# Kernel optimization log

Measured on AMD Instinct MI355X. Metric: run time of the kernel, lower is better.

## Reference

```python
"""Hybrid interleaved decoder trunk: 4 layers alternating a causal Conformer convolution module (even layers) and a causal multi-scale pooling mixer (odd layers).
Each layer is macaron style: x += 1/2 SwiGLU(RMSNorm(x)); x += Mixer(RMSNorm(x)); x += 1/2 SwiGLU(RMSNorm(x)). A final RMSNorm closes the trunk.
Input x: (BATCH, SEQ, D_MODEL) float32. Output: (BATCH, SEQ, D_MODEL).
"""
import jax, jax.numpy as jnp
from jax import lax

D_MODEL = 1024
BATCH = 8
SEQ = 2048
DEPTH = 4

D_FF = 2816
CONV_WIDTH = 31
POOL_WINDOWS = (2, 4, 8, 16)
N_POOL_GROUPS = len(POOL_WINDOWS)
POOL_GROUP = D_MODEL // N_POOL_GROUPS
N_MIXERS = 2
N_CONV_LAYERS = (DEPTH + 1) // 2
N_POOL_LAYERS = DEPTH // 2
EPS = 1e-6


def rms_norm(x, g):
    xf = x.astype(jnp.float32)
    y = xf * lax.rsqrt(jnp.mean(xf * xf, axis=-1, keepdims=True) + EPS)
    return (y * g.astype(jnp.float32)).astype(x.dtype)


def layer_norm(x, g, b):
    xf = x.astype(jnp.float32)
    mu = jnp.mean(xf, axis=-1, keepdims=True)
    xc = xf - mu
    var = jnp.mean(xc * xc, axis=-1, keepdims=True)
    y = xc * lax.rsqrt(var + EPS) * g.astype(jnp.float32) + b.astype(jnp.float32)
    return y.astype(x.dtype)


def swiglu(h, w_gate, w_up, w_down):
    return (jax.nn.silu(h @ w_gate) * (h @ w_up)) @ w_down


def conv_module(h, w_in, b_in, dw, dw_b, ln_g, ln_b, w_out, b_out):
    """Causal Conformer convolution module. h: (B, T, D)."""
    u = h @ w_in + b_in
    a, gate = jnp.split(u, 2, axis=-1)
    v = a * jax.nn.sigmoid(gate)
    rhs = dw[:, None, :].astype(v.dtype)
    v = lax.conv_general_dilated(
        v, rhs, window_strides=(1,), padding=[(CONV_WIDTH - 1, 0)],
        dimension_numbers=("NWC", "WIO", "NWC"), feature_group_count=D_MODEL)
    v = v + dw_b
    v = layer_norm(v, ln_g, ln_b)
    v = jax.nn.silu(v)
    return v @ w_out + b_out


def pool_mixer(h, w_groups, scale):
    """Causal multi-scale pooling mixer. h: (B, T, D); w_groups: (G, Dg, Dg); scale: (D,)."""
    T = h.shape[1]
    hf = h.astype(jnp.float32)
    csum = jnp.cumsum(hf, axis=1)
    t_idx = jnp.arange(T)
    outs = []
    for g, w in enumerate(POOL_WINDOWS):
        sl = slice(g * POOL_GROUP, (g + 1) * POOL_GROUP)
        c = csum[:, :, sl]
        lagged = jnp.pad(c[:, :T - w], ((0, 0), (w, 0), (0, 0)))
        cnt = jnp.minimum(t_idx + 1, w).astype(jnp.float32)[None, :, None]
        pooled = (c - lagged) / cnt - hf[:, :, sl]
        outs.append(jnp.einsum("btc,cd->btd", pooled.astype(h.dtype), w_groups[g]))
    return jnp.concatenate(outs, axis=-1) * scale


def setup_inputs(seed: int = 0) -> dict:
    key = jax.random.key(seed)
    ks = jax.random.split(key, 20)
    f32 = jnp.float32
    D, F, K, Dg = D_MODEL, D_FF, CONV_WIDTH, POOL_GROUP
    nrm = lambda k, shape, s: jax.random.normal(k, shape, f32) * s
    x = jax.random.normal(ks[0], (BATCH, SEQ, D), f32)
    ffn_norm = 1.0 + nrm(ks[1], (DEPTH, 2, D), 0.02)
    ffn_w_gate = nrm(ks[2], (DEPTH, 2, D, F), D ** -0.5)
    ffn_w_up = nrm(ks[3], (DEPTH, 2, D, F), D ** -0.5)
    ffn_w_down = nrm(ks[4], (DEPTH, 2, F, D), F ** -0.5)
    mix_norm = 1.0 + nrm(ks[5], (DEPTH, D), 0.02)
    conv_w_in = nrm(ks[6], (N_CONV_LAYERS, D, 2 * D), D ** -0.5)
    conv_b_in = nrm(ks[7], (N_CONV_LAYERS, 2 * D), 0.02)
    conv_dw = nrm(ks[8], (N_CONV_LAYERS, K, D), K ** -0.5)
    conv_dw_b = nrm(ks[9], (N_CONV_LAYERS, D), 0.02)
    conv_ln_g = 1.0 + nrm(ks[10], (N_CONV_LAYERS, D), 0.02)
    conv_ln_b = nrm(ks[11], (N_CONV_LAYERS, D), 0.02)
    conv_w_out = nrm(ks[12], (N_CONV_LAYERS, D, D), D ** -0.5)
    conv_b_out = nrm(ks[13], (N_CONV_LAYERS, D), 0.02)
    pool_w = nrm(ks[14], (N_POOL_LAYERS, N_POOL_GROUPS, Dg, Dg), Dg ** -0.5)
    pool_scale = 1.0 + nrm(ks[15], (N_POOL_LAYERS, D), 0.02)
    final_norm = 1.0 + nrm(ks[16], (D,), 0.02)
    return {"x": x, "ffn_norm": ffn_norm, "ffn_w_gate": ffn_w_gate, "ffn_w_up": ffn_w_up,
            "ffn_w_down": ffn_w_down, "mix_norm": mix_norm, "conv_w_in": conv_w_in,
            "conv_b_in": conv_b_in, "conv_dw": conv_dw, "conv_dw_b": conv_dw_b,
            "conv_ln_g": conv_ln_g, "conv_ln_b": conv_ln_b, "conv_w_out": conv_w_out,
            "conv_b_out": conv_b_out, "pool_w": pool_w, "pool_scale": pool_scale,
            "final_norm": final_norm}


def reference(x, ffn_norm, ffn_w_gate, ffn_w_up, ffn_w_down, mix_norm, conv_w_in,
              conv_b_in, conv_dw, conv_dw_b, conv_ln_g, conv_ln_b, conv_w_out,
              conv_b_out, pool_w, pool_scale, final_norm):
    for i in range(DEPTH):
        x = x + 0.5 * swiglu(rms_norm(x, ffn_norm[i, 0]), ffn_w_gate[i, 0],
                             ffn_w_up[i, 0], ffn_w_down[i, 0])
        h = rms_norm(x, mix_norm[i])
        j = i // N_MIXERS
        if i % N_MIXERS == 0:
            x = x + conv_module(h, conv_w_in[j], conv_b_in[j], conv_dw[j], conv_dw_b[j],
                                conv_ln_g[j], conv_ln_b[j], conv_w_out[j], conv_b_out[j])
        else:
            x = x + pool_mixer(h, pool_w[j], pool_scale[j])
        x = x + 0.5 * swiglu(rms_norm(x, ffn_norm[i, 1]), ffn_w_gate[i, 1],
                             ffn_w_up[i, 1], ffn_w_down[i, 1])
    return rms_norm(x, final_norm)
```

## Files before the change

kernel.hip:

```cpp
#include <hip/hip_runtime.h>
#include <hip/hip_cooperative_groups.h>
#include <cstdio>
#include <cstdint>
namespace cg = cooperative_groups;

#ifndef PROBE_MASK
#define PROBE_MASK 0
#endif
#ifndef MK_PER_PHASE
#define MK_PER_PHASE 0
#endif

#define GAS __attribute__((address_space(1)))
#define LAS __attribute__((address_space(3)))
typedef unsigned short bf16_t;
typedef short bf16x8 __attribute__((ext_vector_type(8)));
typedef float f32x4 __attribute__((ext_vector_type(4)));
typedef float f32x2 __attribute__((ext_vector_type(2)));
typedef unsigned u32x4 __attribute__((ext_vector_type(4)));
typedef unsigned u32x2 __attribute__((ext_vector_type(2)));

constexpr int D = 1024, FF = 2816, BATCH = 8, SEQ = 2048, M = BATCH * SEQ, DEPTH = 4, CONVW = 31;
constexpr float EPS = 1e-6f;
constexpr int NWAVES = 8;
// ... 77 lines not shown
                for (int n = 0; n < 2; ++n)
#pragma unroll
                    for (int jp = 0; jp < 2; ++jp) {
                        const f32x2 g = (f32x2){acc[ai][0][m][n][2 * jp], acc[ai][0][m][n][2 * jp + 1]}, up = (f32x2){acc[ai][1][m][n][2 * jp], acc[ai][1][m][n][2 * jp + 1]};
                        const f32x2 t = g * c1;
                        f32x2 e; e.x = __builtin_amdgcn_exp2f(t.x); e.y = __builtin_amdgcn_exp2f(t.y);
                        const f32x2 d = e + 1.0f;
                        f32x2 q; q.x = __builtin_amdgcn_rcpf(d.x); q.y = __builtin_amdgcn_rcpf(d.y);
                        h[2 * n + jp] = (g * up) * (q * r2);
                    }
                u32x4 w; w.x = cvt_pk_bf16(h[0].x, h[0].y); w.y = cvt_pk_bf16(h[1].x, h[1].y); w.z = cvt_pk_bf16(h[2].x, h[2].y); w.w = cvt_pk_bf16(h[3].x, h[3].y);
                *(u32x4*)(H + (size_t)(row0 + ai * HALF + m * 16) * ldh + col0) = w;
            }
        }
    }
};
struct EpiGLU {
    bf16_t* V; const float* ssq; const float* bias;
    __device__ __forceinline__ void prefetch(const Unit& u, int wr, int lane, float (&pre)[2]) const {
        const int rb = u.pm * BM + wr * 64 + lane;
        pre[0] = ssq[rb]; pre[1] = ssq[rb + HALF];
    }
    __device__ __forceinline__ void operator()(const f32x4 (&acc)[2][2][4][2], const Unit& u, int wr, int wc, int fr, int fq, const float (&pre)[2]) const {
        const int row0 = u.pm * BM + wr * 64 + fr, col0 = u.pn * HALF + wc * 32 + 8 * fq;
        f32x4 ba[2], bg[2];
#pragma unroll
        for (int n = 0; n < 2; ++n) { ba[n] = *(const f32x4*)(bias + col0 + 4 * n); bg[n] = *(const f32x4*)(bias + D + col0 + 4 * n); }
#pragma unroll
        for (int ai = 0; ai < 2; ++ai) {
            const float rl = __builtin_amdgcn_rsqf(pre[ai] * (1.0f / D) + EPS);
#pragma unroll
            for (int m = 0; m < 4; ++m) {
                const float r = __shfl(rl, m * 16 + fr);
                float h[8];
#pragma unroll
                for (int n = 0; n < 2; ++n)
#pragma unroll
                    for (int j = 0; j < 4; ++j) { const float a = acc[ai][0][m][n][j] * r + ba[n][j], g = acc[ai][1][m][n][j] * r + bg[n][j]; h[4 * n + j] = a * fast_sigmoid(g); }
                u32x4 w; w.x = cvt_pk_bf16(h[0], h[1]); w.y = cvt_pk_bf16(h[2], h[3]); w.z = cvt_pk_bf16(h[4], h[5]); w.w = cvt_pk_bf16(h[6], h[7]);
                *(u32x4*)(V + (size_t)(row0 + ai * HALF + m * 16) * D + col0) = w;
            }
        }
    }
};
struct EpiResid {
    const float* base; float* out; bf16_t* xb; const float* bias; float* ssq_out;
    __device__ __forceinline__ void prefetch(const Unit&, int, int, float (&pre)[2]) const { pre[0] = 0.f; pre[1] = 0.f; }
    __device__ __forceinline__ void operator()(const f32x4 (&acc)[2][2][4][2], const Unit& u, int wr, int wc, int fr, int fq, const float (&)[2]) const {
        const int row0 = u.pm * BM + wr * 64 + fr, col0 = u.pn * BM + wc * 32 + 8 * fq;
        f32x4 bv[2][2];
#pragma unroll
        for (int bj = 0; bj < 2; ++bj)
#pragma unroll
            for (int n = 0; n < 2; ++n) bv[bj][n] = bias ? *(const f32x4*)(bias + col0 + bj * HALF + 4 * n) : (f32x4){0.f, 0.f, 0.f, 0.f};
#pragma unroll
        for (int ai = 0; ai < 2; ++ai)
#pragma unroll
            for (int mp = 0; mp < 4; mp += 4) {
                f32x4 b[4][2][2];
#pragma unroll
                for (int mm = 0; mm < 4; ++mm)
#pragma unroll
                    for (int bj = 0; bj < 2; ++bj) { const size_t off = (size_t)(row0 + ai * HALF + (mp + mm) * 16) * D + col0 + bj * HALF;
                        b[mm][bj][0] = *(const f32x4*)(base + off); b[mm][bj][1] = *(const f32x4*)(base + off + 4); }
#pragma unroll
                for (int mm = 0; mm < 4; ++mm) {
                    const int m = mp + mm; const int row = row0 + ai * HALF + m * 16; const size_t off = (size_t)row * D + col0; float s = 0.f;
#pragma unroll
                    for (int bj = 0; bj < 2; ++bj) {
                        const f32x4 v0 = b[mm][bj][0] + acc[ai][bj][m][0] + bv[bj][0], v1 = b[mm][bj][1] + acc[ai][bj][m][1] + bv[bj][1];
                        *(f32x4*)(out + off + bj * HALF) = v0; *(f32x4*)(out + off + bj * HALF + 4) = v1;
                        u32x4 w; w.x = cvt_pk_bf16(v0[0], v0[1]); w.y = cvt_pk_bf16(v0[2], v0[3]); w.z = cvt_pk_bf16(v1[0], v1[1]); w.w = cvt_pk_bf16(v1[2], v1[3]);
// ... 36 lines not shown
                }
                asm volatile("" ::: "memory");
            }
        asm volatile("s_waitcnt vmcnt(0)" ::: "memory");
        unsigned* cnt = pcnt + 64 * u.pm;
        if ((threadIdx.x & 63) == 0) (void)__hip_atomic_fetch_add(cnt, 1u, __ATOMIC_RELAXED, __HIP_MEMORY_SCOPE_AGENT);
        { unsigned sp = 0;
          while ((unsigned)__builtin_amdgcn_readfirstlane((int)__hip_atomic_load(cnt, __ATOMIC_RELAXED, __HIP_MEMORY_SCOPE_AGENT)) < 32u) { __builtin_amdgcn_s_sleep(1);
              if ((++sp & 255u) == 0u) { if (__hip_atomic_load(tmo, __ATOMIC_RELAXED, __HIP_MEMORY_SCOPE_AGENT)) break; if (sp > (1u << 18)) { atomicAdd(tmo, 1u); break; } } } }
        f32x4 gv[2][2];
#pragma unroll
        for (int bj = 0; bj < 2; ++bj)
#pragma unroll
            for (int n = 0; n < 2; ++n) gv[bj][n] = *(const f32x4*)(gain + col0 + bj * HALF + 4 * n);
        float rs[2][4];
#pragma unroll
        for (int ai = 0; ai < 2; ++ai)
#pragma unroll
            for (int m = 0; m < 4; ++m) rs[ai][m] = __hip_atomic_load(ssq_out + row0 + ai * HALF + m * 16, __ATOMIC_RELAXED, __HIP_MEMORY_SCOPE_AGENT);
#pragma unroll
        for (int ai = 0; ai < 2; ++ai)
#pragma unroll
            for (int m = 0; m < 4; ++m) {
                const float r = __builtin_amdgcn_rsqf(rs[ai][m] * (1.0f / D) + EPS); const size_t off = (size_t)(row0 + ai * HALF + m * 16) * D + col0;
#pragma unroll
                for (int bj = 0; bj < 2; ++bj) {
                    __builtin_nontemporal_store(acc[ai][bj][m][0] * r * gv[bj][0], (f32x4*)(out + off + bj * HALF));
                    __builtin_nontemporal_store(acc[ai][bj][m][1] * r * gv[bj][1], (f32x4*)(out + off + bj * HALF + 4));
                }
            }
    }
};

template <class Epi, bool ALIGN_EPI, bool SP2 = false>
__device__ __forceinline__ void gemm_phase(LAS unsigned char* lds, const Gemm g, const StaticOrder& S, const Epi& E, const int tid) {
    const int wid = __builtin_amdgcn_readfirstlane(tid >> 6), lane = tid & 63, wr = wid >> 2, wc = wid & 3, fr = lane & 15, fq = lane >> 4;
    const int K = g.K, nt = K / BK;
    unsigned voffA[2], voffB[2];
#pragma unroll
    for (int i = 0; i < 2; ++i) { int R, C; stage_rc(tid * 16 + i * 8192, R, C); const int Rb = (R & ~31) + perm32(R & 31);
        voffA[i] = (unsigned)(R * g.lda + C) * 2u; voffB[i] = (unsigned)(Rb * g.ldb + C) * 2u; }
    const size_t kstep = (size_t)(BK * 2);
    const size_t hstepA = (size_t)HALF * g.lda * 2, hstepB = (size_t)HALF * g.ldb * 2;
    const size_t tstepA = 2 * hstepA, tstepB = 2 * hstepB;
    const unsigned ldsw = (unsigned)wid * 1024u;
    const int aoff = lds_byte(wr * 64 + fr, fq * 8), boff = lds_byte(wc * 32 + fr, fq * 8);
#define PG8_SA(b, h) (((b) * 2 + (h)) * HTB)
#define PG8_SB(b, h) ((4 + (b) * 2 + (h)) * HTB)
#define PG8_STAGE(bufoff, gbase, voff) do { _Pragma("unroll") for (int _i = 0; _i < 2; ++_i) \
        __builtin_amdgcn_global_load_lds((const unsigned*)((const char*)(gbase) + (voff)[_i]), (LAS unsigned*)(lds + (bufoff) + ldsw + _i * 8192), 16, 0, 0); } while (0)
#define PG8_LDA(dst, b, h) do { _Pragma("unroll") for (int m = 0; m < 4; ++m) _Pragma("unroll") for (int k = 0; k < 2; ++k) dst[m][k] = *(const LAS bf16x8*)(lds + PG8_SA(b, h) + aoff + m * 2048 + k * 1024); } while (0)
#define PG8_LDB(dst, b, h) do { _Pragma("unroll") for (int n = 0; n < 2; ++n) _Pragma("unroll") for (int k = 0; k < 2; ++k) dst[n][k] = *(const LAS bf16x8*)(lds + PG8_SB(b, h) + boff + n * 2048 + k * 1024); } while (0)
#define PG8_MMA(ai, bj, At, Bt) do { __builtin_amdgcn_s_setprio(1); _Pragma("unroll") for (int m = 0; m < 4; ++m) _Pragma("unroll") for (int n = 0; n < 2; ++n) _Pragma("unroll") for (int k = 0; k < 2; ++k) \
        acc[ai][bj][m][n] = __builtin_amdgcn_mfma_f32_16x16x32_bf16(Bt[n][k], At[m][k], acc[ai][bj][m][n], 0, 0, 0); __builtin_amdgcn_s_setprio(0); } while (0)
#define PG8_WAIT_V(n) asm volatile("s_waitcnt vmcnt(" #n ")" ::: "memory")
#define PG8_WAIT_L(n) asm volatile("s_waitcnt lgkmcnt(" #n ")" ::: "memory")
#define PG8_BAR __builtin_amdgcn_s_barrier()
#define PG8_SCHED __builtin_amdgcn_sched_barrier(0)
    Unit cur, nxt; int ui = 0;
    if (!S.next(0, cur)) return;
    f32x4 acc[2][2][4][2];
#pragma unroll
    for (int a = 0; a < 2; ++a)
#pragma unroll
        for (int b = 0; b < 2; ++b)
#pragma unroll
            for (int m = 0; m < 4; ++m)
#pragma unroll
                for (int n = 0; n < 2; ++n) acc[a][b][m][n] = (f32x4){0.f, 0.f, 0.f, 0.f};
    bf16x8 At[4][2], B0[2][2], B1[2][2];
    float pre[2]; E.prefetch(cur, wr, lane, pre);
    const char* cA = (const char*)g.A + (size_t)cur.pm * tstepA + (size_t)cur.pn * g.a_pn_bytes + (cur.half == 2 ? hstepA : (size_t)0); const char* cB = (const char*)g.Bt + (size_t)cur.pn * tstepB;
    if constexpr (SP2) {
    PG8_STAGE(PG8_SB(0, 0), cB, voffB); PG8_STAGE(PG8_SB(0, 1), cB + hstepB, voffB); PG8_STAGE(PG8_SA(0, 0), cA, voffA); PG8_STAGE(PG8_SA(0, 1), cA + hstepA, voffA);
    if (wr == 1) PG8_BAR;
    PG8_WAIT_V(2); PG8_BAR;
    PG8_STAGE(PG8_SB(1, 0), cB + kstep, voffB); PG8_STAGE(PG8_SA(1, 0), cA + kstep, voffA); PG8_STAGE(PG8_SB(1, 1), cB + hstepB + kstep, voffB);
    PG8_WAIT_V(6); PG8_BAR;
    } else {
    PG8_STAGE(PG8_SB(0, 0), cB, voffB); PG8_STAGE(PG8_SA(0, 0), cA, voffA); PG8_STAGE(PG8_SB(0, 1), cB + hstepB, voffB); PG8_STAGE(PG8_SA(0, 1), cA + hstepA, voffA);
    if (wr == 1) PG8_BAR;
    PG8_WAIT_V(4); PG8_BAR;
    PG8_STAGE(PG8_SB(1, 0), cB + kstep, voffB); PG8_STAGE(PG8_SA(1, 0), cA + kstep, voffA); PG8_STAGE(PG8_SB(1, 1), cB + hstepB + kstep, voffB);
    PG8_WAIT_V(6); PG8_BAR;
    }
    for (;;) {
        const bool has_next = S.next(ui + 1, nxt);
        const char* nA = has_next ? (const char*)g.A + (size_t)nxt.pm * tstepA + (size_t)nxt.pn * g.a_pn_bytes + (nxt.half == 2 ? hstepA : (size_t)0) : cA;
        const bool full = (cur.half == 0); const char* nB = has_next ? (const char*)g.Bt + (size_t)nxt.pn * tstepB : cB;
        for (int t = 0; t < nt; t += 2) {
            const bool last = (t == nt - 2);
            const char* a1 = cA + (size_t)(t + 1) * kstep;
            const char* a2 = last ? nA : cA + (size_t)(t + 2) * kstep; const char* b2 = last ? nB : cB + (size_t)(t + 2) * kstep;
            const char* a3 = a2 + kstep; const char* b3 = b2 + kstep;
            if constexpr (SP2) {
            PG8_LDB(B0, 0, 0); PG8_LDB(B1, 0, 1); PG8_SCHED; PG8_LDA(At, 0, 0); PG8_STAGE(PG8_SA(1, 1), a1 + hstepA, voffA);
            PG8_WAIT_V(8); PG8_WAIT_L(0); PG8_BAR; PG8_MMA(0, 0, At, B0); PG8_MMA(0, 1, At, B1); PG8_BAR; PG8_SCHED;
            if (full) PG8_LDA(At, 0, 1); PG8_STAGE(PG8_SB(0, 0), b2, voffB); PG8_STAGE(PG8_SB(0, 1), b2 + hstepB, voffB); PG8_STAGE(PG8_SA(0, 0), a2, voffA);
            PG8_WAIT_V(8); PG8_WAIT_L(0); PG8_BAR; if (full) { PG8_MMA(1, 0, At, B0); PG8_MMA(1, 1, At, B1); } PG8_BAR; PG8_SCHED;
            PG8_LDB(B0, 1, 0); PG8_LDB(B1, 1, 1); PG8_SCHED; PG8_LDA(At, 1, 0); PG8_STAGE(PG8_SA(0, 1), a2 + hstepA, voffA);
            PG8_WAIT_V(8); PG8_WAIT_L(0); PG8_BAR; PG8_MMA(0, 0, At, B0); PG8_MMA(0, 1, At, B1); PG8_BAR; PG8_SCHED;
            if (full) PG8_LDA(At, 1, 1); PG8_STAGE(PG8_SB(1, 0), b3, voffB); PG8_STAGE(PG8_SB(1, 1), b3 + hstepB, voffB); PG8_STAGE(PG8_SA(1, 0), a3, voffA);
            PG8_WAIT_V(8); PG8_WAIT_L(0); PG8_BAR; if (full) { PG8_MMA(1, 0, At, B0); PG8_MMA(1, 1, At, B1); } PG8_BAR; PG8_SCHED;
            } else {
            PG8_LDB(B0, 0, 0); PG8_SCHED; PG8_LDA(At, 0, 0); PG8_STAGE(PG8_SA(1, 1), a1 + hstepA, voffA);
            PG8_WAIT_L(8); PG8_BAR; PG8_WAIT_L(0); PG8_MMA(0, 0, At, B0); PG8_BAR; PG8_SCHED;
            PG8_LDB(B1, 0, 1); PG8_STAGE(PG8_SB(0, 0), b2, voffB);
            PG8_BAR; PG8_WAIT_L(0); PG8_MMA(0, 1, At, B1); PG8_BAR;
            if (full) PG8_LDA(At, 0, 1); PG8_STAGE(PG8_SA(0, 0), a2, voffA);
            PG8_BAR; PG8_WAIT_L(0); if (full) PG8_MMA(1, 0, At, B0); PG8_BAR; PG8_SCHED;
            PG8_STAGE(PG8_SB(0, 1), b2 + hstepB, voffB);
            PG8_WAIT_V(6); PG8_BAR; if (full) PG8_MMA(1, 1, At, B1); PG8_BAR;
            PG8_LDB(B0, 1, 0); PG8_SCHED; PG8_LDA(At, 1, 0); PG8_STAGE(PG8_SA(0, 1), a2 + hstepA, voffA);
            PG8_WAIT_L(8); PG8_BAR; PG8_WAIT_L(0); PG8_MMA(0, 0, At, B0); PG8_BAR; PG8_SCHED;
            PG8_LDB(B1, 1, 1); PG8_STAGE(PG8_SB(1, 0), b3, voffB);
            PG8_BAR; PG8_WAIT_L(0); PG8_MMA(0, 1, At, B1); PG8_BAR;
            if (full) PG8_LDA(At, 1, 1); PG8_STAGE(PG8_SA(1, 0), a3, voffA);
            PG8_BAR; PG8_WAIT_L(0); if (full) PG8_MMA(1, 0, At, B0); PG8_BAR; PG8_SCHED;
            PG8_STAGE(PG8_SB(1, 1), b3 + hstepB, voffB);
            PG8_WAIT_V(6); PG8_BAR; if (full) PG8_MMA(1, 1, At, B1); PG8_BAR;
            }
        }
        if constexpr (ALIGN_EPI) { if (wr == 0) PG8_BAR; }
        E(acc, cur, wr, wc, fr, fq, pre);
        if (!has_next) break;
        E.prefetch(nxt, wr, lane, pre);
#pragma unroll
        for (int a = 0; a < 2; ++a)
#pragma unroll
            for (int b = 0; b < 2; ++b)
#pragma unroll
                for (int m = 0; m < 4; ++m)
#pragma unroll
                    for (int n = 0; n < 2; ++n) acc[a][b][m][n] = (f32x4){0.f, 0.f, 0.f, 0.f};
        cur = nxt; cA = nA; cB = nB; ++ui;
        if constexpr (ALIGN_EPI) { if (wr == 1) PG8_BAR; }
    }
    PG8_WAIT_V(0);
    if constexpr (!ALIGN_EPI) { if (wr == 0) PG8_BAR; }
    PG8_BAR;
#undef PG8_SA
#undef PG8_SB
#undef PG8_STAGE
#undef PG8_LDA
#undef PG8_LDB
#undef PG8_MMA
#undef PG8_WAIT_V
#undef PG8_WAIT_L
#undef PG8_BAR
#undef PG8_SCHED
}
}

#define XB_TMO      128
#define XB_XCNT(j)  (256  + 64 * (j))
#define XB_XSUB(j)  (1280 + 64 * (j))
#define XB_XGEN(j)  (2304 + 64 * (j))
#define XB_TOP      3328
#define XB_TOPGEN   3392
#define XCD_BAR_WORDS 3456
#define XB_SPIN_CAP (1u << 18)
__device__ __forceinline__ unsigned xb_ld(unsigned* p)              { return __hip_atomic_load(p, __ATOMIC_RELAXED, __HIP_MEMORY_SCOPE_AGENT); }
__device__ __forceinline__ unsigned xb_add(unsigned* p, unsigned v) { return __hip_atomic_fetch_add(p, v, __ATOMIC_RELAXED, __HIP_MEMORY_SCOPE_AGENT); }
__device__ __forceinline__ unsigned xb_xcc_id() { return (unsigned)__builtin_amdgcn_s_getreg((3 << 11) | 20) & 0xFu; }
#define XB_SPIN(cond, bar) do { unsigned _sp = 0; while (cond) { __builtin_amdgcn_s_sleep(1); \
    if ((++_sp & 255u) == 0u) { if (xb_ld(&(bar)[XB_TMO])) break; if (_sp > XB_SPIN_CAP) { atomicAdd(&(bar)[XB_TMO], 1u); break; } } } } while (0)
struct XcdBarrier { unsigned* bar; unsigned x; volatile LAS unsigned* st; };
__device__ __forceinline__ XcdBarrier xcd_barrier_post(unsigned* bar, volatile LAS unsigned* st) {
    XcdBarrier b; b.bar = bar; b.x = xb_xcc_id(); b.st = st;
    if (threadIdx.x == 0) (void)xb_add(&bar[XB_XCNT(b.x)], 1u);
    return b;
}
__device__ __forceinline__ void xcd_barrier_complete(unsigned* bar, unsigned x, unsigned& nloc, unsigned& nx) {
    const unsigned G = gridDim.x * gridDim.y * gridDim.z;
    unsigned sum, cnt, mine, sp = 0u;
    for (;;) {
        sum = 0u; cnt = 0u; mine = 0u;
#pragma unroll
        for (unsigned j = 0; j < 16; ++j) { const unsigned c = xb_ld(&bar[XB_XCNT(j)]); sum += c; cnt += (c > 0u) ? 1u : 0u; mine = (j == x) ? c : mine; }
        if (sum == G) break;
        __builtin_amdgcn_s_sleep(1);
        if ((++sp & 255u) == 0u) { if (xb_ld(&bar[XB_TMO])) break; if (sp > XB_SPIN_CAP) { atomicAdd(&bar[XB_TMO], 1u); break; } }
    }
    nloc = mine > 0u ? mine : 1u; nx = cnt > 0u ? cnt : 1u;
}
__device__ __forceinline__ void xcd_barrier(const XcdBarrier& b) {
    asm volatile("s_waitcnt vmcnt(0)" ::: "memory");
    __syncthreads();
    if (threadIdx.x == 0) {
        unsigned* bar = b.bar;
        __builtin_amdgcn_s_waitcnt(0);
        unsigned nloc = b.st[0], nx = b.st[1];
        if (nloc == 0u) { xcd_barrier_complete(bar, b.x, nloc, nx); b.st[0] = nloc; b.st[1] = nx; }
        const unsigned old = xb_add(&bar[XB_XSUB(b.x)], 1u);
        const unsigned gen = old / nloc;
        if (old + 1u == (gen + 1u) * nloc) {
            __builtin_amdgcn_fence(__ATOMIC_RELEASE, "agent");
            asm volatile("s_waitcnt vmcnt(0)" ::: "memory");
            const unsigned og = xb_add(&bar[XB_TOP], 1u);
            const unsigned tg = og / nx;
            if (og + 1u == (tg + 1u) * nx) xb_add(&bar[XB_TOPGEN], 1u);
            else XB_SPIN(xb_ld(&bar[XB_TOPGEN]) == tg, bar);
            __builtin_amdgcn_fence(__ATOMIC_ACQUIRE, "agent");
            xb_add(&bar[XB_XGEN(b.x)], 1u);
            asm volatile("s_waitcnt vmcnt(0)" ::: "memory");
        } else {
            XB_SPIN(xb_ld(&bar[XB_XGEN(b.x)]) == gen, bar);
            __builtin_amdgcn_fence(__ATOMIC_ACQUIRE, "agent");
            asm volatile("s_waitcnt vmcnt(0)" ::: "memory");
        }
    }
    __syncthreads();
}

constexpr int CW_GMASK = 512, CW_GCNT = 1024, CW_GTMO = 2048, CW_PCNT = 8192;
__device__ __forceinline__ void group_barrier(unsigned* ctl, int grp, unsigned target) {
    asm volatile("s_waitcnt vmcnt(0)" ::: "memory");
    __syncthreads();
    if (threadIdx.x == 0) {
        __builtin_amdgcn_s_waitcnt(0);
        unsigned* cnt = ctl + CW_GCNT + 64 * grp;
        (void)xb_add(cnt, 1u);
        unsigned sp = 0;
        while (xb_ld(cnt) < target) { __builtin_amdgcn_s_sleep(1);
            if ((++sp & 255u) == 0u) { if (xb_ld(ctl + CW_GTMO)) break; if (sp > XB_SPIN_CAP) { atomicAdd(ctl + CW_GTMO, 1u); break; } } }
        __builtin_amdgcn_fence(__ATOMIC_ACQUIRE, "agent");
        asm volatile("s_waitcnt vmcnt(0)" ::: "memory");
    }
    __syncthreads();
}

struct Args { const float* in[17]; float* out; unsigned char* ws; int ph_lo, ph_hi; };

__device__ __forceinline__ void p0_item(const float* src, int lds_, bf16_t* dst, int Kdst, const float* gk, const float* sn, float cst, LAS float* scr, int lane) {
    f32x4 v[16];
#pragma unroll
    for (int i = 0; i < 16; ++i) v[i] = __builtin_nontemporal_load((const f32x4*)(src + (size_t)(4 * i + (lane >> 4)) * lds_ + 4 * (lane & 15)));
#pragma unroll
    for (int i = 0; i < 16; ++i) { LAS float* p = scr + (4 * i + (lane >> 4)) * 65 + 4 * (lane & 15); p[0] = v[i][0]; p[1] = v[i][1]; p[2] = v[i][2]; p[3] = v[i][3]; }
    const int c = lane & 7, r = lane >> 3;
    float gs[8];
#pragma unroll
    for (int i = 0; i < 8; ++i) gs[i] = (gk ? gk[8 * c + i] : 1.0f) * cst;
    LDS_WAIT(); asm volatile("" ::: "memory");
#pragma unroll
    for (int j = 0; j < 8; ++j) {
        const int n = r + 8 * j; const float s = sn ? sn[n] : 1.0f; const LAS float* p = scr + (8 * c) * 65 + n;
        float x[8];
#pragma unroll
        for (int i = 0; i < 8; ++i) x[i] = p[i * 65] * gs[i] * s;
        u32x4 o; o.x = cvt_pk_bf16(x[0], x[1]); o.y = cvt_pk_bf16(x[2], x[3]); o.z = cvt_pk_bf16(x[4], x[5]); o.w = cvt_pk_bf16(x[6], x[7]);
        __builtin_nontemporal_store(o, (u32x4*)(dst + (size_t)n * Kdst + 8 * c));
    }
    LDS_WAIT(); asm volatile("" ::: "memory");
}
// ... 162 lines not shown
#pragma unroll
                    for (int i = 0; i < 8; ++i) { const int k = jj - i; if (k >= 0 && k <= 30) ac[i] += w[k] * v; }
                }
#pragma unroll
                for (int i = 0; i < 8; ++i) y[8 * q + i] = ac[i];
            }
            {
                const bool b5 = (lane & 32) != 0, b4 = (lane & 16) != 0, b3 = (lane & 8) != 0, b2 = (lane & 4) != 0, b1 = (lane & 2) != 0;
                float x16[16], x8[8], x4[4], x2[2], x1;
#pragma unroll
                for (int i = 0; i < 16; ++i) { const float s1 = y[i][0] + y[i][1], s2 = y[i][0] * y[i][0] + y[i][1] * y[i][1];
                    const float snd = b5 ? s1 : s2, kp = b5 ? s2 : s1; x16[i] = kp + __shfl_xor(snd, 32); }
#pragma unroll
                for (int i = 0; i < 8; ++i) { const float snd = b4 ? x16[i] : x16[8 + i], kp = b4 ? x16[8 + i] : x16[i]; x8[i] = kp + __shfl_xor(snd, 16); }
#pragma unroll
                for (int i = 0; i < 4; ++i) { const float snd = b3 ? x8[i] : x8[4 + i], kp = b3 ? x8[4 + i] : x8[i]; x4[i] = kp + __shfl_xor(snd, 8); }
#pragma unroll
                for (int i = 0; i < 2; ++i) { const float snd = b2 ? x4[i] : x4[2 + i], kp = b2 ? x4[2 + i] : x4[i]; x2[i] = kp + __shfl_xor(snd, 4); }
                { const float snd = b1 ? x2[0] : x2[1], kp = b1 ? x2[1] : x2[0]; x1 = kp + __shfl_xor(snd, 2); }
                x1 += __shfl_xor(x1, 1);
                if ((lane & 1) == 0) ((LAS float*)red)[(((hf * 16 + ((lane >> 1) & 15)) * 8 + wave) << 1) + (b5 ? 1 : 0)] = x1;
            }
            LDS_WAIT(); __syncthreads();
            float mean_l = 0.f, rstd_l = 0.f;
            if (lane < 16) {
                float s1 = 0.f, s2 = 0.f;
#pragma unroll
                for (int k = 0; k < 8; ++k) { const f32x2 p = red[(hf * 16 + lane) * 8 + k]; s1 += p[0]; s2 += p[1]; }
                mean_l = s1 * (1.0f / D); const float var = s2 * (1.0f / D) - mean_l * mean_l;
                rstd_l = __builtin_amdgcn_rsqf((var > 0.f ? var : 0.f) + EPS);
            }
#pragma unroll
            for (int o = 0; o < 16; ++o) {
                const float mean = __shfl(mean_l, o), rstd = __shfl(rstd_l, o);
                const f32x2 z = (y[o] - mean) * rstd * gg + bb;
                const float o0 = z[0] * fast_sigmoid(z[0]), o1 = z[1] * fast_sigmoid(z[1]);
                *(unsigned*)(C + (size_t)(m0 + hf * 16 + o) * D + c) = cvt_pk_bf16(o0, o1);
            }
        }
        __syncthreads();
    }
    __syncthreads();
}

__global__ void __launch_bounds__(NWAVES * 64, 2) trunk_fwd(Args args) {
    extern __shared__ __attribute__((aligned(16))) unsigned char lds_raw[];
    LAS unsigned char* lds = (LAS unsigned char*)lds_raw;
    const int tid0 = threadIdx.x;
    const int G = gridDim.x; const int bx = blockIdx.x; const int vcu = (G % 8 == 0) ? (bx % 8) * (G / 8) + bx / 8 : bx;
    unsigned char* ws = args.ws;
    volatile LAS unsigned* MISC = (volatile LAS unsigned*)(lds + LDSCTL_OFF);
    for (int u = tid0; u < (LDS_BYTES - LDSCTL_OFF) / 4; u += NWAVES * 64) MISC[u] = 0u;
    __syncthreads();
#if !MK_PER_PHASE
    XcdBarrier bar = xcd_barrier_post((unsigned*)(ws + WS_CTL) + CW_BAR, MISC + 8);
    if (tid0 == 0) atomicOr((unsigned*)(ws + WS_CTL) + CW_GMASK + 64 * (bx & 7), 1u << xb_xcc_id());
    unsigned fast = 0u, gb_epoch = 0u;
#endif
    bf16_t* const XB = (bf16_t*)(ws + WS_XB); bf16_t* const HB = (bf16_t*)(ws + WS_H);
    bf16_t* const VB = (bf16_t*)(ws + WS_V); bf16_t* const CB = (bf16_t*)(ws + WS_C); bf16_t* const PB = (bf16_t*)(ws + WS_P);
    float* const SSQ = (float*)(ws + WS_SSQ);
    float* const xo = args.out;

    const int lo = args.ph_lo, hi = args.ph_hi;
#pragma unroll 1
    for (int ph = lo; ph < hi; ++ph) {
        int ty, L = 0, s = 0;
        if (ph == 0) ty = 0;
        else if (ph == 27) ty = 8;
        else {
            const int q = ph - 1; int r;
            if (q < 7) { L = 0; r = q; } else if (q < 13) { L = 1; r = q - 7; } else if (q < 20) { L = 2; r = q - 13; } else { L = 3; r = q - 20; }
            if ((L & 1) == 0) { const int tab = r; ty = (tab == 0 || tab == 5) ? 1 : (tab == 1 || tab == 6) ? 2 : (tab == 2) ? 3 : (tab == 3) ? 4 : 5; s = (tab >= 5) ? 1 : 0; }
            else { const int tab = r; ty = (tab == 0 || tab == 4) ? 1 : (tab == 1 || tab == 5) ? 2 : (tab == 2) ? 6 : 7; s = (tab >= 4) ? 1 : 0; }
        }
        const int f = 2 * L + s, j = L >> 1;
#if PROBE_MASK
        const int nrep = ((PROBE_MASK >> ty) & 1) ? 2 : 1;
#pragma unroll 1
        for (int rep = 0; rep < nrep; ++rep) {
        const bool dummy = (rep == 1);
#else
        {
        const bool dummy = false;
#endif
        int tid = tid0; asm volatile("" : "+v"(tid));
        const int lane = tid & 63, wave = __builtin_amdgcn_readfirstlane(tid >> 6);
        float* const o_f32 = dummy ? (float*)(ws + WS_END) : xo; bf16_t* const o_xb = dummy ? (bf16_t*)(ws + WS_END) : XB;
        if (ty == 0) {
            p0_prologue(args, lds, vcu, G, wave, lane);
        } else if (ty == 1) {
            pg8::Gemm g{XB, (const bf16_t*)(ws + WS_WGU) + (size_t)f * 2 * FF * D, D, D, D, 0};
            pg8::StaticOrder S; S.init(2 * FF, bx);
            pg8::EpiSwiGLU E{HB, FF, SSQ + (size_t)(3 * L + 2 * s) * M, dummy};
            pg8::gemm_phase<pg8::EpiSwiGLU, true>(lds, g, S, E, tid);
        } else if (ty == 2) {
            pg8::Gemm g{HB, (const bf16_t*)(ws + WS_WD) + (size_t)f * D * FF, FF, FF, FF, 0};
            pg8::StaticOrder S; S.init(D, bx);
            if (L == DEPTH - 1 && s == 1 && !dummy) {
                pg8::StaticOrder S2; S2.init(D, bx);
                pg8::EpiFinal EF{xo, xo, args.in[16], SSQ + (size_t)12 * M, (unsigned*)(ws + WS_CTL) + CW_PCNT, (unsigned*)(ws + WS_CTL) + CW_GTMO};
                pg8::gemm_phase<pg8::EpiFinal, true>(lds, g, S2, EF, tid);
            } else {
            const bool xb_dead = ((L & 1) == 1 && s == 0) || (L == DEPTH - 1 && s == 1);
            pg8::EpiResid E{(f == 0) ? args.in[0] : xo, o_f32, xb_dead ? (bf16_t*)nullptr : o_xb, nullptr, SSQ + (size_t)(dummy ? 14 : 3 * L + 2 * s + 1) * M};
            pg8::gemm_phase<pg8::EpiResid, true>(lds, g, S, E, tid);
            }
        } else if (ty == 3) {
            pg8::Gemm g{XB, (const bf16_t*)(ws + WS_WIN) + (size_t)j * 2 * D * D, D, D, D, 0};
            pg8::StaticOrder S; S.init(2 * D, bx);
            pg8::EpiGLU E{VB, SSQ + (size_t)(3 * L + 1) * M, args.in[7] + (size_t)j * 2 * D};
            pg8::gemm_phase<pg8::EpiGLU, true>(lds, g, S, E, tid);
        } else if (ty == 4) {
            conv_phase(VB, CB, args.in[8] + (size_t)j * CONVW * D, args.in[9] + j * D, args.in[10] + j * D, args.in[11] + j * D, lds, vcu, G, tid, wave, lane);
        } else if (ty == 5) {
            pg8::Gemm g{CB, (const bf16_t*)(ws + WS_WOUT) + (size_t)j * D * D, D, D, D, 0};
            pg8::StaticOrder S; S.init(D, bx);
            pg8::EpiResid E{xo, o_f32, o_xb, args.in[13] + j * D, SSQ + (size_t)(dummy ? 14 : 3 * L + 2) * M};
            pg8::gemm_phase<pg8::EpiResid, true>(lds, g, S, E, tid);
        } else if (ty == 6) {
            pool_phase(xo, SSQ + (size_t)(3 * L + 1) * M, PB, vcu, G, tid, wave, lane);
        } else if (ty == 7) {
            pg8::Gemm g{PB, (const bf16_t*)(ws + WS_WP) + (size_t)j * D * 256, D, 256, 256, 512};
            pg8::StaticOrder S; S.init(D, bx);
            pg8::EpiResid E{xo, o_f32, o_xb, nullptr, SSQ + (size_t)(dummy ? 14 : 3 * L + 2) * M};
            pg8::gemm_phase<pg8::EpiResid, true>(lds, g, S, E, tid);
        } else {
            final_phase(xo, SSQ + (size_t)12 * M, args.in[16], vcu, G, wave, lane);
        }
        }
#if !MK_PER_PHASE
        if (ph + 1 < hi) {
            if (ph == 0) {
                if (lo < 0) cg::this_grid().sync();
                xcd_barrier(bar);
                if (tid0 == 0) { unsigned ok = (G == 256) ? 1u : 0u;
                    unsigned all = 0u;
                    for (int gi = 0; gi < 8; ++gi) { const unsigned mk = xb_ld((unsigned*)(ws + WS_CTL) + CW_GMASK + 64 * gi); if (__builtin_popcount(mk) != 1) ok = 0u; all |= mk; }
                    if (__builtin_popcount(all) != 8) ok = 0u;
                    MISC[16] = ok; }
                __syncthreads();
                fast = (unsigned)__builtin_amdgcn_readfirstlane((int)MISC[16]);
            }
            else if (fast) { ++gb_epoch; group_barrier((unsigned*)(ws + WS_CTL), bx & 7, gb_epoch * 32u); }
            else xcd_barrier(bar);
        }
#endif
    }
}

extern "C" void kernel_launch(void* const* d_in, const int* in_sizes, int n_in, void* d_out, int out_size, void* d_ws, size_t ws_size, hipStream_t stream) {
    static int grid = 0;
    if (grid == 0) {
        if (n_in != 17 || in_sizes[0] != M * D || out_size != M * D || ws_size < WS_END) { fprintf(stderr, "kernel_launch: unexpected shapes (n_in %d, in0 %d, out %d, ws %zu); nothing launched\n", n_in, n_in > 0 ? in_sizes[0] : -1, out_size, ws_size); grid = -1; return; }
        int dev = 0, cus = 0, per_cu = 0;
        if (hipGetDevice(&dev) != hipSuccess || hipDeviceGetAttribute(&cus, hipDeviceAttributeMultiprocessorCount, dev) != hipSuccess) { grid = -1; return; }
        if (hipFuncSetAttribute((const void*)trunk_fwd, hipFuncAttributeMaxDynamicSharedMemorySize, LDS_BYTES) != hipSuccess) { fprintf(stderr, "kernel_launch: hipFuncSetAttribute failed\n"); grid = -1; return; }
        if (hipOccupancyMaxActiveBlocksPerMultiprocessor(&per_cu, (const void*)trunk_fwd, NWAVES * 64, LDS_BYTES) != hipSuccess || per_cu < 1) { fprintf(stderr, "kernel_launch: occupancy query says %d blocks per CU\n", per_cu); per_cu = 1; }
        (void)hipGetLastError();
        grid = cus * (per_cu > 1 ? 1 : per_cu);
        if (grid != 256) { fprintf(stderr, "kernel_launch: this kernel's unit order is built for a 256-CU device (got %d); nothing launched\n", grid); grid = -1; return; }
    }
    if (grid < 0) return;
    if (hipMemsetAsync((char*)d_ws + WS_CTL, 0, CTL_ZERO_BYTES, stream) != hipSuccess) { fprintf(stderr, "kernel_launch: hipMemsetAsync failed\n"); return; }
    Args a{};
    for (int i = 0; i < 17; ++i) a.in[i] = (const float*)d_in[i];
    a.out = (float*)d_out; a.ws = (unsigned char*)d_ws;
#if MK_PER_PHASE
    for (int ph = 0; ph < 27; ++ph) { a.ph_lo = ph; a.ph_hi = ph + 1; hipLaunchKernelGGL(trunk_fwd, dim3(grid), dim3(NWAVES * 64), LDS_BYTES, stream, a); }
#else
    a.ph_lo = 0; a.ph_hi = 27;
    void* kargs[] = {&a};
    hipError_t e = hipLaunchCooperativeKernel((const void*)trunk_fwd, dim3(grid), dim3(NWAVES * 64), kargs, LDS_BYTES, stream);
    if (e != hipSuccess) fprintf(stderr, "kernel_launch: cooperative launch failed: %s (grid %d)\n", hipGetErrorString(e), grid);
#endif
}
```

Before: 2.684 ms.

## Prefetch next GEMM phase's first weight tiles during the group barrier

Splits the group barrier into arrive and wait. Between the two, each block issues async global-to-LDS loads of the first two K-steps of the next phase's weight (B) tiles, and the next GEMM's prologue then stages only A. This hides weight-load latency behind barrier wait time. It also removes the non-SP2 pipeline variant, rewrites the GLU epilogue sigmoid as paired exp2/rcp, and swaps the conv shuffles for readlane.

```diff
diff --git a/kernel.hip b/kernel.hip
--- a/kernel.hip
+++ b/kernel.hip
@@ -133,12 +133,21 @@
 #pragma unroll
             for (int m = 0; m < 4; ++m) {
                 const float r = __shfl(rl, m * 16 + fr);
-                float h[8];
+                const float c1 = r * -1.4426950408889634f;
+                f32x2 h[4];
 #pragma unroll
                 for (int n = 0; n < 2; ++n)
 #pragma unroll
-                    for (int j = 0; j < 4; ++j) { const float a = acc[ai][0][m][n][j] * r + ba[n][j], g = acc[ai][1][m][n][j] * r + bg[n][j]; h[4 * n + j] = a * fast_sigmoid(g); }
-                u32x4 w; w.x = cvt_pk_bf16(h[0], h[1]); w.y = cvt_pk_bf16(h[2], h[3]); w.z = cvt_pk_bf16(h[4], h[5]); w.w = cvt_pk_bf16(h[6], h[7]);
+                    for (int jp = 0; jp < 2; ++jp) {
+                        const f32x2 av = (f32x2){acc[ai][0][m][n][2 * jp], acc[ai][0][m][n][2 * jp + 1]}, gv = (f32x2){acc[ai][1][m][n][2 * jp], acc[ai][1][m][n][2 * jp + 1]};
+                        const f32x2 bav = (f32x2){ba[n][2 * jp], ba[n][2 * jp + 1]}, bgs = (f32x2){bg[n][2 * jp], bg[n][2 * jp + 1]} * -1.4426950408889634f;
+                        const f32x2 t = gv * c1 + bgs;
+                        f32x2 e; e.x = __builtin_amdgcn_exp2f(t.x); e.y = __builtin_amdgcn_exp2f(t.y);
+                        const f32x2 d = e + 1.0f;
+                        f32x2 q; q.x = __builtin_amdgcn_rcpf(d.x); q.y = __builtin_amdgcn_rcpf(d.y);
+                        h[2 * n + jp] = (av * r + bav) * q;
+                    }
+                u32x4 w; w.x = cvt_pk_bf16(h[0].x, h[0].y); w.y = cvt_pk_bf16(h[1].x, h[1].y); w.z = cvt_pk_bf16(h[2].x, h[2].y); w.w = cvt_pk_bf16(h[3].x, h[3].y);
                 *(u32x4*)(V + (size_t)(row0 + ai * HALF + m * 16) * D + col0) = w;
             }
         }
@@ -241,8 +250,8 @@
     }
 };
 
-template <class Epi, bool ALIGN_EPI, bool SP2 = false>
-__device__ __forceinline__ void gemm_phase(LAS unsigned char* lds, const Gemm g, const StaticOrder& S, const Epi& E, const int tid) {
+template <class Epi, bool ALIGN_EPI>
+__device__ __forceinline__ void gemm_phase(LAS unsigned char* lds, const Gemm g, const StaticOrder& S, const Epi& E, const int tid, const bool bpre) {
     const int wid = __builtin_amdgcn_readfirstlane(tid >> 6), lane = tid & 63, wr = wid >> 2, wc = wid & 3, fr = lane & 15, fq = lane >> 4;
     const int K = g.K, nt = K / BK;
     unsigned voffA[2], voffB[2];
@@ -280,16 +289,16 @@
     bf16x8 At[4][2], B0[2][2], B1[2][2];
     float pre[2]; E.prefetch(cur, wr, lane, pre);
     const char* cA = (const char*)g.A + (size_t)cur.pm * tstepA + (size_t)cur.pn * g.a_pn_bytes + (cur.half == 2 ? hstepA : (size_t)0); const char* cB = (const char*)g.Bt + (size_t)cur.pn * tstepB;
-    if constexpr (SP2) {
+    if (bpre) {
+        PG8_STAGE(PG8_SA(0, 0), cA, voffA); PG8_STAGE(PG8_SA(0, 1), cA + hstepA, voffA);
+        if (wr == 1) PG8_BAR;
+        PG8_WAIT_V(2); PG8_BAR;
+        PG8_STAGE(PG8_SA(1, 0), cA + kstep, voffA);
+        PG8_WAIT_V(2); PG8_BAR;
+    } else {
     PG8_STAGE(PG8_SB(0, 0), cB, voffB); PG8_STAGE(PG8_SB(0, 1), cB + hstepB, voffB); PG8_STAGE(PG8_SA(0, 0), cA, voffA); PG8_STAGE(PG8_SA(0, 1), cA + hstepA, voffA);
     if (wr == 1) PG8_BAR;
     PG8_WAIT_V(2); PG8_BAR;
-    PG8_STAGE(PG8_SB(1, 0), cB + kstep, voffB); PG8_STAGE(PG8_SA(1, 0), cA + kstep, voffA); PG8_STAGE(PG8_SB(1, 1), cB + hstepB + kstep, voffB);
-    PG8_WAIT_V(6); PG8_BAR;
-    } else {
-    PG8_STAGE(PG8_SB(0, 0), cB, voffB); PG8_STAGE(PG8_SA(0, 0), cA, voffA); PG8_STAGE(PG8_SB(0, 1), cB + hstepB, voffB); PG8_STAGE(PG8_SA(0, 1), cA + hstepA, voffA);
-    if (wr == 1) PG8_BAR;
-    PG8_WAIT_V(4); PG8_BAR;
     PG8_STAGE(PG8_SB(1, 0), cB + kstep, voffB); PG8_STAGE(PG8_SA(1, 0), cA + kstep, voffA); PG8_STAGE(PG8_SB(1, 1), cB + hstepB + kstep, voffB);
     PG8_WAIT_V(6); PG8_BAR;
     }
@@ -302,7 +311,6 @@
             const char* a1 = cA + (size_t)(t + 1) * kstep;
             const char* a2 = last ? nA : cA + (size_t)(t + 2) * kstep; const char* b2 = last ? nB : cB + (size_t)(t + 2) * kstep;
             const char* a3 = a2 + kstep; const char* b3 = b2 + kstep;
-            if constexpr (SP2) {
             PG8_LDB(B0, 0, 0); PG8_LDB(B1, 0, 1); PG8_SCHED; PG8_LDA(At, 0, 0); PG8_STAGE(PG8_SA(1, 1), a1 + hstepA, voffA);
             PG8_WAIT_V(8); PG8_WAIT_L(0); PG8_BAR; PG8_MMA(0, 0, At, B0); PG8_MMA(0, 1, At, B1); PG8_BAR; PG8_SCHED;
             if (full) PG8_LDA(At, 0, 1); PG8_STAGE(PG8_SB(0, 0), b2, voffB); PG8_STAGE(PG8_SB(0, 1), b2 + hstepB, voffB); PG8_STAGE(PG8_SA(0, 0), a2, voffA);
@@ -311,24 +319,6 @@
             PG8_WAIT_V(8); PG8_WAIT_L(0); PG8_BAR; PG8_MMA(0, 0, At, B0); PG8_MMA(0, 1, At, B1); PG8_BAR; PG8_SCHED;
             if (full) PG8_LDA(At, 1, 1); PG8_STAGE(PG8_SB(1, 0), b3, voffB); PG8_STAGE(PG8_SB(1, 1), b3 + hstepB, voffB); PG8_STAGE(PG8_SA(1, 0), a3, voffA);
             PG8_WAIT_V(8); PG8_WAIT_L(0); PG8_BAR; if (full) { PG8_MMA(1, 0, At, B0); PG8_MMA(1, 1, At, B1); } PG8_BAR; PG8_SCHED;
-            } else {
-            PG8_LDB(B0, 0, 0); PG8_SCHED; PG8_LDA(At, 0, 0); PG8_STAGE(PG8_SA(1, 1), a1 + hstepA, voffA);
-            PG8_WAIT_L(8); PG8_BAR; PG8_WAIT_L(0); PG8_MMA(0, 0, At, B0); PG8_BAR; PG8_SCHED;
-            PG8_LDB(B1, 0, 1); PG8_STAGE(PG8_SB(0, 0), b2, voffB);
-            PG8_BAR; PG8_WAIT_L(0); PG8_MMA(0, 1, At, B1); PG8_BAR;
-            if (full) PG8_LDA(At, 0, 1); PG8_STAGE(PG8_SA(0, 0), a2, voffA);
-            PG8_BAR; PG8_WAIT_L(0); if (full) PG8_MMA(1, 0, At, B0); PG8_BAR; PG8_SCHED;
-            PG8_STAGE(PG8_SB(0, 1), b2 + hstepB, voffB);
-            PG8_WAIT_V(6); PG8_BAR; if (full) PG8_MMA(1, 1, At, B1); PG8_BAR;
-            PG8_LDB(B0, 1, 0); PG8_SCHED; PG8_LDA(At, 1, 0); PG8_STAGE(PG8_SA(0, 1), a2 + hstepA, voffA);
-            PG8_WAIT_L(8); PG8_BAR; PG8_WAIT_L(0); PG8_MMA(0, 0, At, B0); PG8_BAR; PG8_SCHED;
-            PG8_LDB(B1, 1, 1); PG8_STAGE(PG8_SB(1, 0), b3, voffB);
-            PG8_BAR; PG8_WAIT_L(0); PG8_MMA(0, 1, At, B1); PG8_BAR;
-            if (full) PG8_LDA(At, 1, 1); PG8_STAGE(PG8_SA(1, 0), a3, voffA);
-            PG8_BAR; PG8_WAIT_L(0); if (full) PG8_MMA(1, 0, At, B0); PG8_BAR; PG8_SCHED;
-            PG8_STAGE(PG8_SB(1, 1), b3 + hstepB, voffB);
-            PG8_WAIT_V(6); PG8_BAR; if (full) PG8_MMA(1, 1, At, B1); PG8_BAR;
-            }
         }
         if constexpr (ALIGN_EPI) { if (wr == 0) PG8_BAR; }
         E(acc, cur, wr, wc, fr, fq, pre);
@@ -358,6 +348,19 @@
 #undef PG8_WAIT_L
 #undef PG8_BAR
 #undef PG8_SCHED
+}
+__device__ __forceinline__ void gemm_preissue_B(LAS unsigned char* lds, const bf16_t* Bt, int ldb, int pn, const int tid) {
+    const int wid = __builtin_amdgcn_readfirstlane(tid >> 6);
+    const size_t hstepB = (size_t)HALF * ldb * 2, kstep = (size_t)(BK * 2);
+    const char* cB = (const char*)Bt + (size_t)pn * 2 * hstepB;
+    const unsigned ldsw = (unsigned)wid * 1024u;
+#pragma unroll
+    for (int i = 0; i < 2; ++i) { int R, C; stage_rc(tid * 16 + i * 8192, R, C); const int Rb = (R & ~31) + perm32(R & 31);
+        const unsigned vo = (unsigned)(Rb * ldb + C) * 2u;
+        __builtin_amdgcn_global_load_lds((const unsigned*)(cB + vo), (LAS unsigned*)(lds + (4 + 0) * HTB + ldsw + i * 8192), 16, 0, 0);
+        __builtin_amdgcn_global_load_lds((const unsigned*)(cB + hstepB + vo), (LAS unsigned*)(lds + (4 + 1) * HTB + ldsw + i * 8192), 16, 0, 0);
+        __builtin_amdgcn_global_load_lds((const unsigned*)(cB + kstep + vo), (LAS unsigned*)(lds + (4 + 2) * HTB + ldsw + i * 8192), 16, 0, 0);
+        __builtin_amdgcn_global_load_lds((const unsigned*)(cB + hstepB + kstep + vo), (LAS unsigned*)(lds + (4 + 3) * HTB + ldsw + i * 8192), 16, 0, 0); }
 }
 }
 
@@ -423,13 +426,14 @@
 }
 
 constexpr int CW_GMASK = 512, CW_GCNT = 1024, CW_GTMO = 2048, CW_PCNT = 8192;
-__device__ __forceinline__ void group_barrier(unsigned* ctl, int grp, unsigned target) {
+__device__ __forceinline__ void group_barrier_arrive(unsigned* ctl, int grp) {
     asm volatile("s_waitcnt vmcnt(0)" ::: "memory");
     __syncthreads();
+    if (threadIdx.x == 0) { __builtin_amdgcn_s_waitcnt(0); (void)xb_add(ctl + CW_GCNT + 64 * grp, 1u); }
+}
+__device__ __forceinline__ void group_barrier_wait(unsigned* ctl, int grp, unsigned target) {
     if (threadIdx.x == 0) {
-        __builtin_amdgcn_s_waitcnt(0);
         unsigned* cnt = ctl + CW_GCNT + 64 * grp;
-        (void)xb_add(cnt, 1u);
         unsigned sp = 0;
         while (xb_ld(cnt) < target) { __builtin_amdgcn_s_sleep(1);
             if ((++sp & 255u) == 0u) { if (xb_ld(ctl + CW_GTMO)) break; if (sp > XB_SPIN_CAP) { atomicAdd(ctl + CW_GTMO, 1u); break; } } }
@@ -658,7 +662,7 @@
             }
 #pragma unroll
             for (int o = 0; o < 16; ++o) {
-                const float mean = __shfl(mean_l, o), rstd = __shfl(rstd_l, o);
+                const float mean = __builtin_bit_cast(float, __builtin_amdgcn_readlane(__builtin_bit_cast(int, mean_l), o)), rstd = __builtin_bit_cast(float, __builtin_amdgcn_readlane(__builtin_bit_cast(int, rstd_l), o));
                 const f32x2 z = (y[o] - mean) * rstd * gg + bb;
                 const float o0 = z[0] * fast_sigmoid(z[0]), o1 = z[1] * fast_sigmoid(z[1]);
                 *(unsigned*)(C + (size_t)(m0 + hf * 16 + o) * D + c) = cvt_pk_bf16(o0, o1);
@@ -669,6 +673,15 @@
     __syncthreads();
 }
 
+__device__ __forceinline__ void decode_phase(int ph, int& ty, int& L, int& s) {
+    L = 0; s = 0;
+    if (ph == 0) { ty = 0; return; }
+    if (ph >= 27) { ty = 8; return; }
+    const int q = ph - 1; int r;
+    if (q < 7) { L = 0; r = q; } else if (q < 13) { L = 1; r = q - 7; } else if (q < 20) { L = 2; r = q - 13; } else { L = 3; r = q - 20; }
+    if ((L & 1) == 0) { ty = (r == 0 || r == 5) ? 1 : (r == 1 || r == 6) ? 2 : (r == 2) ? 3 : (r == 3) ? 4 : 5; s = (r >= 5) ? 1 : 0; }
+    else { ty = (r == 0 || r == 4) ? 1 : (r == 1 || r == 5) ? 2 : (r == 2) ? 6 : 7; s = (r >= 4) ? 1 : 0; }
+}
 __global__ void __launch_bounds__(NWAVES * 64, 2) trunk_fwd(Args args) {
     extern __shared__ __attribute__((aligned(16))) unsigned char lds_raw[];
     LAS unsigned char* lds = (LAS unsigned char*)lds_raw;
@@ -689,17 +702,10 @@
     float* const xo = args.out;
 
     const int lo = args.ph_lo, hi = args.ph_hi;
+    bool bpre = false;
 #pragma unroll 1
     for (int ph = lo; ph < hi; ++ph) {
-        int ty, L = 0, s = 0;
-        if (ph == 0) ty = 0;
-        else if (ph == 27) ty = 8;
-        else {
-            const int q = ph - 1; int r;
-            if (q < 7) { L = 0; r = q; } else if (q < 13) { L = 1; r = q - 7; } else if (q < 20) { L = 2; r = q - 13; } else { L = 3; r = q - 20; }
-            if ((L & 1) == 0) { const int tab = r; ty = (tab == 0 || tab == 5) ? 1 : (tab == 1 || tab == 6) ? 2 : (tab == 2) ? 3 : (tab == 3) ? 4 : 5; s = (tab >= 5) ? 1 : 0; }
-            else { const int tab = r; ty = (tab == 0 || tab == 4) ? 1 : (tab == 1 || tab == 5) ? 2 : (tab == 2) ? 6 : 7; s = (tab >= 4) ? 1 : 0; }
-        }
+        int ty, L, s; decode_phase(ph, ty, L, s);
         const int f = 2 * L + s, j = L >> 1;
 #if PROBE_MASK
         const int nrep = ((PROBE_MASK >> ty) & 1) ? 2 : 1;
@@ -719,38 +725,38 @@
             pg8::Gemm g{XB, (const bf16_t*)(ws + WS_WGU) + (size_t)f * 2 * FF * D, D, D, D, 0};
             pg8::StaticOrder S; S.init(2 * FF, bx);
             pg8::EpiSwiGLU E{HB, FF, SSQ + (size_t)(3 * L + 2 * s) * M, dummy};
-            pg8::gemm_phase<pg8::EpiSwiGLU, true>(lds, g, S, E, tid);
+            pg8::gemm_phase<pg8::EpiSwiGLU, true>(lds, g, S, E, tid, bpre);
         } else if (ty == 2) {
             pg8::Gemm g{HB, (const bf16_t*)(ws + WS_WD) + (size_t)f * D * FF, FF, FF, FF, 0};
             pg8::StaticOrder S; S.init(D, bx);
             if (L == DEPTH - 1 && s == 1 && !dummy) {
                 pg8::StaticOrder S2; S2.init(D, bx);
                 pg8::EpiFinal EF{xo, xo, args.in[16], SSQ + (size_t)12 * M, (unsigned*)(ws + WS_CTL) + CW_PCNT, (unsigned*)(ws + WS_CTL) + CW_GTMO};
-                pg8::gemm_phase<pg8::EpiFinal, true>(lds, g, S2, EF, tid);
+                pg8::gemm_phase<pg8::EpiFinal, true>(lds, g, S2, EF, tid, bpre);
             } else {
             const bool xb_dead = ((L & 1) == 1 && s == 0) || (L == DEPTH - 1 && s == 1);
             pg8::EpiResid E{(f == 0) ? args.in[0] : xo, o_f32, xb_dead ? (bf16_t*)nullptr : o_xb, nullptr, SSQ + (size_t)(dummy ? 14 : 3 * L + 2 * s + 1) * M};
-            pg8::gemm_phase<pg8::EpiResid, true>(lds, g, S, E, tid);
+            pg8::gemm_phase<pg8::EpiResid, true>(lds, g, S, E, tid, bpre);
             }
         } else if (ty == 3) {
             pg8::Gemm g{XB, (const bf16_t*)(ws + WS_WIN) + (size_t)j * 2 * D * D, D, D, D, 0};
             pg8::StaticOrder S; S.init(2 * D, bx);
             pg8::EpiGLU E{VB, SSQ + (size_t)(3 * L + 1) * M, args.in[7] + (size_t)j * 2 * D};
-            pg8::gemm_phase<pg8::EpiGLU, true>(lds, g, S, E, tid);
+            pg8::gemm_phase<pg8::EpiGLU, true>(lds, g, S, E, tid, bpre);
         } else if (ty == 4) {
             conv_phase(VB, CB, args.in[8] + (size_t)j * CONVW * D, args.in[9] + j * D, args.in[10] + j * D, args.in[11] + j * D, lds, vcu, G, tid, wave, lane);
         } else if (ty == 5) {
             pg8::Gemm g{CB, (const bf16_t*)(ws + WS_WOUT) + (size_t)j * D * D, D, D, D, 0};
             pg8::StaticOrder S; S.init(D, bx);
             pg8::EpiResid E{xo, o_f32, o_xb, args.in[13] + j * D, SSQ + (size_t)(dummy ? 14 : 3 * L + 2) * M};
-            pg8::gemm_phase<pg8::EpiResid, true>(lds, g, S, E, tid);
+            pg8::gemm_phase<pg8::EpiResid, true>(lds, g, S, E, tid, bpre);
         } else if (ty == 6) {
             pool_phase(xo, SSQ + (size_t)(3 * L + 1) * M, PB, vcu, G, tid, wave, lane);
         } else if (ty == 7) {
             pg8::Gemm g{PB, (const bf16_t*)(ws + WS_WP) + (size_t)j * D * 256, D, 256, 256, 512};
             pg8::StaticOrder S; S.init(D, bx);
             pg8::EpiResid E{xo, o_f32, o_xb, nullptr, SSQ + (size_t)(dummy ? 14 : 3 * L + 2) * M};
-            pg8::gemm_phase<pg8::EpiResid, true>(lds, g, S, E, tid);
+            pg8::gemm_phase<pg8::EpiResid, true>(lds, g, S, E, tid, bpre);
         } else {
             final_phase(xo, SSQ + (size_t)12 * M, args.in[16], vcu, G, wave, lane);
         }
@@ -767,9 +773,26 @@
                     MISC[16] = ok; }
                 __syncthreads();
                 fast = (unsigned)__builtin_amdgcn_readfirstlane((int)MISC[16]);
-            }
-            else if (fast) { ++gb_epoch; group_barrier((unsigned*)(ws + WS_CTL), bx & 7, gb_epoch * 32u); }
-            else xcd_barrier(bar);
+                bpre = false;
+            }
+            else if (fast) {
+                ++gb_epoch; group_barrier_arrive((unsigned*)(ws + WS_CTL), bx & 7);
+                int nty, nL, ns; decode_phase(ph + 1, nty, nL, ns); const int nf = 2 * nL + ns, nj = nL >> 1;
+                bpre = (nty == 1 || nty == 2 || nty == 3 || nty == 5 || nty == 7);
+                if (bpre) {
+                    int tidn = tid0; asm volatile("" : "+v"(tidn));
+                    const bf16_t* nB; int nldb, nN;
+                    if (nty == 1) { nB = (const bf16_t*)(ws + WS_WGU) + (size_t)nf * 2 * FF * D; nldb = D; nN = 2 * FF; }
+                    else if (nty == 2) { nB = (const bf16_t*)(ws + WS_WD) + (size_t)nf * D * FF; nldb = FF; nN = D; }
+                    else if (nty == 3) { nB = (const bf16_t*)(ws + WS_WIN) + (size_t)nj * 2 * D * D; nldb = D; nN = 2 * D; }
+                    else if (nty == 5) { nB = (const bf16_t*)(ws + WS_WOUT) + (size_t)nj * D * D; nldb = D; nN = D; }
+                    else { nB = (const bf16_t*)(ws + WS_WP) + (size_t)nj * D * 256; nldb = 256; nN = D; }
+                    pg8::StaticOrder nS; nS.init(nN, bx); pg8::Unit nu; (void)nS.next(0, nu);
+                    pg8::gemm_preissue_B(lds, nB, nldb, nu.pn, tidn);
+                }
+                group_barrier_wait((unsigned*)(ws + WS_CTL), bx & 7, gb_epoch * 32u);
+            }
+            else { bpre = false; xcd_barrier(bar); }
         }
 #endif
     }
```

After: 2.617 ms (median of 3 runs). 2.5% less time.
